# Kernel tuning notes

Measured on AMD Instinct MI355X. Metric: run time of the kernel, lower is better.

Reference implementation:

```python
import math
import jax
import jax.numpy as jnp
from jax import lax
import numpy as np

D_MODEL = 2048
BATCH = 4
SEQ = 4096
DEPTH = 2

GRID_W = 64
CTX_LEN = 256
N_EVEN = (DEPTH + 1) // 2
N_ODD = DEPTH // 2
N_MOD = 6
Q_BLOCK = 128
ROPE_THETA = 10000.0
EPS = 1e-6

MLA_HEADS = 8
MLA_Q_RANK = 512
MLA_KV_RANK = 512
MLA_NOPE = 128
MLA_ROPE = 64
MLA_V = 128
MLA_QK = MLA_NOPE + MLA_ROPE
GDN_HEADS = 8
GDN_DK = 128
GDN_DV = 128
GDN_CONV = 5
GDN_CHUNK = 64
GDN_QKV = GDN_HEADS * (2 * GDN_DK + GDN_DV)
DIFF_HEADS = 8
DIFF_D = 64
DIFF_DV = 2 * DIFF_D
GLA_HEADS = 4
GLA_DK = 128
GLA_DV = 256
GLA_GATE_RANK = 16
GLA_GATE_NORM = 16.0
GLA_CHUNK = 64
GLA_SUB = 16
FFN_HIDDEN = -(-8 * D_MODEL // (3 * 256)) * 256

AB_SPLITS = (MLA_Q_RANK, MLA_KV_RANK, MLA_ROPE, GDN_QKV, GDN_HEADS * GDN_DV, 2 * GDN_HEADS, 2 * GDN_HEADS)
CD_SPLITS = (DIFF_HEADS * 2 * DIFF_D, DIFF_HEADS * 2 * DIFF_D, DIFF_HEADS * DIFF_DV,
             GLA_HEADS * GLA_DK, GLA_HEADS * GLA_DK, GLA_HEADS * GLA_DV, GLA_HEADS * GLA_DV, 2 * GLA_GATE_RANK)
AB_IN = sum(AB_SPLITS)
CD_IN = sum(CD_SPLITS)
AB_OUT = MLA_HEADS * MLA_V + GDN_HEADS * GDN_DV
CD_OUT = DIFF_HEADS * DIFF_DV + GLA_HEADS * GLA_DV


def rms_norm(x, g):
    xf = x.astype(jnp.float32)
    y = xf * lax.rsqrt(jnp.mean(xf * xf, axis=-1, keepdims=True) + EPS)
    return (y * g.astype(jnp.float32)).astype(x.dtype)


def l2_norm(x):
    xf = x.astype(jnp.float32)
    return (xf * lax.rsqrt(jnp.sum(xf * xf, axis=-1, keepdims=True) + EPS)).astype(x.dtype)


def split_cols(z, sizes):
    return jnp.split(z, np.cumsum(sizes)[:-1].tolist(), axis=-1)


def to_heads(a, n, d):
    return a.reshape(a.shape[:2] + (n, d))


def flat_heads(a):
    return a.reshape(a.shape[:2] + (-1,))


def modulate(x, g, shift, scale):
    return rms_norm(x, g) * (1 + scale) + shift


def swiglu(h, w_gate, w_up, w_down):
    return (jax.nn.silu(h @ w_gate) * (h @ w_up)) @ w_down


def axial_rope_tables(n_tokens, rot_dim):
    rows = n_tokens // GRID_W
    row = jnp.repeat(jnp.arange(rows, dtype=jnp.float32), GRID_W)
    col = jnp.tile(jnp.arange(GRID_W, dtype=jnp.float32), rows)
    axis_dim = rot_dim // 2
    inv_freq = ROPE_THETA ** (-jnp.arange(0, axis_dim, 2, dtype=jnp.float32) / axis_dim)
    ang_r = row[:, None] * inv_freq[None, :]
    ang_c = col[:, None] * inv_freq[None, :]
    return jnp.cos(ang_r), jnp.sin(ang_r), jnp.cos(ang_c), jnp.sin(ang_c)


def _rotate_half(x, cos, sin):
    x1, x2 = jnp.split(x, 2, axis=-1)
    return jnp.concatenate([x1 * cos - x2 * sin, x2 * cos + x1 * sin], axis=-1)


def apply_axial_rope(x, tabs):
    cos_r, sin_r, cos_c, sin_c = tabs
    shape = (1, x.shape[1]) + (1,) * (x.ndim - 3) + (cos_r.shape[-1],)
    xr, xc = jnp.split(x, 2, axis=-1)
    return jnp.concatenate([
        _rotate_half(xr, cos_r.reshape(shape).astype(x.dtype), sin_r.reshape(shape).astype(x.dtype)),
        _rotate_half(xc, cos_c.reshape(shape).astype(x.dtype), sin_c.reshape(shape).astype(x.dtype))], axis=-1)


def sweep_query_blocks(fn, *qs):
    bsz, t = qs[0].shape[:2]
    nb = t // Q_BLOCK
    blocks = tuple(jnp.moveaxis(q.reshape((bsz, nb, Q_BLOCK) + q.shape[2:]), 1, 0) for q in qs)
    out = lax.map(lambda blk: fn(*blk), blocks)
    out = jnp.moveaxis(out, 0, 1)
    return out.reshape((bsz, t) + out.shape[3:])


def softmax_attention(q, k, v, scale):
    def block(qb):
        s = jnp.einsum('bqhd,bkhd->bhqk', qb, k).astype(jnp.float32) * scale
        p = jax.nn.softmax(s, axis=-1).astype(v.dtype)
        return jnp.einsum('bhqk,bkhd->bqhd', p, v)
    return sweep_query_blocks(block, q)


def differential_attention(q, k, v, lam, scale):
    def block(qb):
        s = jnp.einsum('bqhmd,bkhmd->bhmqk', qb, k).astype(jnp.float32) * scale
        p = jax.nn.softmax(s, axis=-1)
        a = (p[:, :, 0] - lam * p[:, :, 1]).astype(v.dtype)
        return jnp.einsum('bhqk,bkhd->bqhd', a, v)
    return sweep_query_blocks(block, q)


def depthwise_conv_centred(x, w):
    taps, ch = w.shape
    pad = taps // 2
    return lax.conv_general_dilated(x, w[:, None, :].astype(x.dtype), window_strides=(1,), padding=[(pad, pad)],
                                    dimension_numbers=('NWC', 'WIO', 'NWC'), feature_group_count=ch)


def gated_delta_chunked(q, k, v, g, beta, s0, with_output):
    bsz, t, h, dk = k.shape
    dv = v.shape[-1]
    c = GDN_CHUNK
    n = t // c
    f32 = jnp.float32

    def chunks(a):
        a = a.astype(f32).reshape((bsz, n, c, h) + a.shape[3:])
        return jnp.moveaxis(a, 3, 1)

    kc, vc, gc, bc = chunks(k), chunks(v), chunks(g), chunks(beta)
    gcum = jnp.cumsum(gc, axis=-1)
    idx = jnp.arange(c)
    incl = idx[:, None] >= idx[None, :]
    strict = idx[:, None] > idx[None, :]
    decay = jnp.where(incl, jnp.exp(jnp.where(incl, gcum[..., :, None] - gcum[..., None, :], 0.0)), 0.0)
    kb = kc * bc[..., None]
    lower = jnp.where(strict, jnp.einsum('bhnid,bhnjd->bhnij', kb, kc) * decay, 0.0)
    rhs = jnp.concatenate([vc * bc[..., None], kb * jnp.exp(gcum)[..., None]], axis=-1)
    sol = lax.linalg.triangular_solve(lower + jnp.eye(c, dtype=f32), rhs, left_side=True, lower=True,
                                      unit_diagonal=True)
    u, w = sol[..., :dv], sol[..., dv:]
    g_last = gcum[..., -1]
    k_end = kc * jnp.exp(g_last[..., None] - gcum)[..., None]
    xs = (u, w, k_end, jnp.exp(g_last))
    if with_output:
        qc = chunks(q)
        qk = jnp.where(incl, jnp.einsum('bhnid,bhnjd->bhnij', qc, kc) * decay, 0.0)
        xs = xs + (qc * jnp.exp(gcum)[..., None], qk)
    xs = tuple(jnp.moveaxis(a, 2, 0) for a in xs)

    def step(state, inp):
        u_n, w_n, kend_n, dl_n = inp[:4]
        v_new = u_n - jnp.einsum('bhcd,bhde->bhce', w_n, state)
        new_state = state * dl_n[..., None, None] + jnp.einsum('bhcd,bhce->bhde', kend_n, v_new)
        if not with_output:
            return new_state, None
        qd_n, qk_n = inp[4:]
        out = jnp.einsum('bhcd,bhde->bhce', qd_n, state) + jnp.einsum('bhij,bhje->bhie', qk_n, v_new)
        return new_state, out

    final, out = lax.scan(step, s0, xs)
    if not with_output:
        return None, final
    out = jnp.moveaxis(jnp.moveaxis(out, 0, 2), 1, 3).reshape(bsz, t, h, dv)
    return out, final


def gla_chunked(q, k, v, glog, s0, with_output):
    bsz, t, h, dk = k.shape
    dv = v.shape[-1]
    c, sub = GLA_CHUNK, GLA_SUB
    n, ns = t // c, c // sub
    f32 = jnp.float32

    def chunks(a):
        return a.astype(f32).reshape(bsz, n, c, h, a.shape[-1]).transpose(1, 0, 3, 2, 4)

    earlier = jnp.arange(c)[None, :] < (jnp.arange(ns) * sub)[:, None]
    tril = jnp.arange(sub)[:, None] >= jnp.arange(sub)[None, :]
    xs = (chunks(k), chunks(v), chunks(glog)) + ((chunks(q),) if with_output else ())

    def step(state, inp):
        k_n, v_n, g_n = inp[:3]
        cum = jnp.cumsum(g_n, axis=-2)
        last = cum[:, :, -1, :]
        new_state = state * jnp.exp(last)[..., None] + jnp.einsum(
            'bhcd,bhce->bhde', k_n * jnp.exp(last[:, :, None, :] - cum), v_n)
        if not with_output:
            return new_state, None
        q_n = inp[3]
        out = jnp.einsum('bhcd,bhde->bhce', q_n * jnp.exp(cum), state)
        cs = cum.reshape(bsz, h, ns, sub, dk)
        qs = q_n.reshape(bsz, h, ns, sub, dk)
        ks = k_n.reshape(bsz, h, ns, sub, dk)
        vs = v_n.reshape(bsz, h, ns, sub, dv)
        ref = jnp.concatenate([jnp.zeros_like(cs[:, :, :1, 0]), cs[:, :, :-1, -1]], axis=2)
        q_ref = qs * jnp.exp(cs - ref[:, :, :, None, :])
        k_ref = jnp.where(earlier[..., None],
                          jnp.exp(jnp.minimum(ref[:, :, :, None, :] - cum[:, :, None, :, :], 0.0)), 0.0) * k_n[:, :, None]
        a_cross = jnp.einsum('bhsid,bhsjd->bhsij', q_ref, k_ref)
        dec = jnp.where(tril[..., None], jnp.exp(jnp.minimum(cs[..., :, None, :] - cs[..., None, :, :], 0.0)), 0.0)
        a_local = jnp.einsum('bhsid,bhsjd,bhsijd->bhsij', qs, ks, dec)
        local = jnp.einsum('bhsij,bhje->bhsie', a_cross, v_n) + jnp.einsum('bhsij,bhsje->bhsie', a_local, vs)
        return new_state, out + local.reshape(bsz, h, c, dv)

    final, out = lax.scan(step, s0, xs)
    if not with_output:
        return None, final
    return out.transpose(1, 0, 3, 2, 4).reshape(bsz, t, h, dv), final


def _direction_inputs(stream, d):
    shared, per_dir = stream
    seq = tuple(shared) + tuple(p[:, :, d] for p in per_dir)
    return seq if d == 0 else tuple(jnp.flip(a, axis=1) for a in seq)


def bidirectional_scan(scan_fn, lat, ctx, state_shape, need_ctx):
    outs_l, outs_c = [], []
    for d in range(2):
        out_c, state_c = scan_fn(*_direction_inputs(ctx, d), jnp.zeros(state_shape, jnp.float32), need_ctx)
        out_l, _ = scan_fn(*_direction_inputs(lat, d), state_c, True)
        if d == 1:
            out_l = jnp.flip(out_l, axis=1)
            out_c = jnp.flip(out_c, axis=1) if need_ctx else None
        outs_l.append(out_l)
        outs_c.append(out_c)
    return outs_l[0] + outs_l[1], (outs_c[0] + outs_c[1] if need_ctx else None)


def mla_queries(q_a, q_a_norm, w_uq, q_norm, tabs):
# ... rest of the reference not shown
```

## Files before the change

### kernel.hip

```cpp
#include <hip/hip_runtime.h>
#include <hip/hip_cooperative_groups.h>
#include <cstdio>
#include <cstdint>
namespace cg = cooperative_groups;

#define DEVI __device__ __forceinline__
typedef unsigned short bf16_t;
typedef short bf16x8 __attribute__((ext_vector_type(8)));
typedef short bf16x4 __attribute__((ext_vector_type(4)));
typedef float f32x4 __attribute__((ext_vector_type(4)));
typedef float f32x2 __attribute__((ext_vector_type(2)));
typedef unsigned u32x4 __attribute__((ext_vector_type(4)));
typedef unsigned u32x2 __attribute__((ext_vector_type(2)));
typedef __bf16 bfv2 __attribute__((ext_vector_type(2)));

constexpr int D = 2048, NB = 4, SEQ = 4096, CTX = 256, TPB = SEQ + CTX  , NT = NB * TPB  ;
constexpr int NCH = TPB / 64;
constexpr int FFN = 5632;
constexpr int AB_IN = 5216, AB_INP = 5376, CD_IN = 6176, CD_INP = 6400;
constexpr int MODN = 6 * D;
constexpr int LDH = 2112, LDZ0 = 5440, LDZ1 = 6464, LDG = 5696, LDW = 2112, LDW5 = 576, LDWF = 5696, LDK = 1600, LDQA = 576, TPS = 4416;
constexpr float EPS = 1e-6f;
constexpr float LOG2E = 1.4426950408889634f;

// ... 198 lines not shown
#pragma unroll
    for (int i = 0; i < 4; ++i) {
      unsigned ow = offW[i], ox = offX[i];
      asm volatile("" : "+v"(ow), "+v"(ox));
      __builtin_amdgcn_global_load_lds((const unsigned*)(wk + ow), (unsigned*)(shm + buf * STAGE_B + wid * 1024 + i * 8192), 16, 0, 0);
      __builtin_amdgcn_global_load_lds((const unsigned*)(xk + ox), (unsigned*)(shm + buf * STAGE_B + TILE_B + wid * 1024 + i * 8192), 16, 0, 0);
    }
  };
  int L = blockIdx.x;
  if (L >= nunits) return;
  int n0, m0, kt0, ntk;
  decode(L, n0, m0, kt0, ntk);
  int b0 = 0;
  stage(0, n0, m0, kt0);
  asm volatile("s_waitcnt vmcnt(0)" ::: "memory");
  __syncthreads();
  while (true) {
    const int Ln = L + gridDim.x;
    const bool has_next = Ln < nunits;
    int n1 = 0, m1 = 0, kt1 = 0, ntk1 = 0;
    if (has_next) decode(Ln, n1, m1, kt1, ntk1);
    f32x4 acc[8][4];
#pragma unroll
    for (int i = 0; i < 8; ++i)
#pragma unroll
      for (int j = 0; j < 4; ++j) acc[i][j] = (f32x4){0.f, 0.f, 0.f, 0.f};
    for (int t = 0; t < ntk; ++t) {
      const int cur = (b0 + t) & 1;
      const bool st_own = t + 1 < ntk, st_next = !st_own && has_next;
      if (wid < 4) {
        if (st_own) stage(cur ^ 1, n0, m0, kt0 + t + 1);
        else if (st_next) stage(cur ^ 1, n1, m1, kt1);
      }
      const char* SAp = shm + cur * STAGE_B + wr * (16 * 1024) + lds_lo;
      const char* SBp = shm + cur * STAGE_B + TILE_B + wc * (8 * 1024) + lds_lo;
#pragma unroll
      for (int ks = 0; ks < 2; ++ks) {
        const int kx = (wid >> 2) ? (1 - 2 * ks) * 1024 : 0;
        bf16x8 At[8], Bf[4];
#pragma unroll
        for (int m = 0; m < 8; ++m) At[m] = *(const bf16x8*)(SAp + (2 * m + ks) * 1024 + kx);
#pragma unroll
        for (int n = 0; n < 4; ++n) Bf[n] = *(const bf16x8*)(SBp + (2 * n + ks) * 1024 + kx);
#pragma unroll
        for (int m = 0; m < 8; ++m)
#pragma unroll
          for (int n = 0; n < 4; ++n) acc[m][n] = mfma16(At[m], Bf[n], acc[m][n]);
        __builtin_amdgcn_sched_barrier(0);
        if (ks == 0 && wid >= 4) {
          if (st_own) stage(cur ^ 1, n0, m0, kt0 + t + 1);
          else if (st_next) stage(cur ^ 1, n1, m1, kt1);
        }
      }
      asm volatile("s_waitcnt vmcnt(0)" ::: "memory");
      __syncthreads();
    }
    epi(acc, n0 + wr * 128, m0 + wc * 64, fr, fq, (MODE == 2 && L >= nfull) ? ((L - nfull) & 7) : -1);
    if (!has_next) break;
    b0 = (b0 + ntk) & 1; L = Ln; n0 = n1; m0 = m1; kt0 = kt1; ntk = ntk1;
  }
}

DEVI void cvt_tile(int sw, const float* __restrict__ src, int ldn, int Nvalid, bf16_t* __restrict__ dst, int ldk, int kt, int nt, int rmul, int roff, float* sm) {
  const int tid = VT;
  const int k0 = kt * 64, n0 = nt * 64;
  vbar(sm);
  {
    const int n4 = (tid & 15) * 4, n = n0 + n4;
    f32x4 v[4];
#pragma unroll
    for (int i = 0; i < 4; ++i) {
      const int kk = (tid >> 4) + 16 * i;
      v[i] = (n < Nvalid) ? *(const f32x4*)(src + (size_t)(k0 + kk) * ldn + n) : (f32x4){0.f, 0.f, 0.f, 0.f};
    }
#pragma unroll
    for (int i = 0; i < 4; ++i) {
      const int kk = (tid >> 4) + 16 * i;
#pragma unroll
      for (int jj = 0; jj < 4; ++jj) sm[(n4 + jj) * 65 + kk] = v[i][jj];
    }
  }
  vbar(sm);
  {
    int nn = tid >> 2, kq = tid & 3, n = n0 + nn;
    int drow = (n >> 4) * rmul + roff + (n & 15);
    const float* s = sm + nn * 65 + kq * 16;
    u32x4 a = {pk2(s[0], s[1]), pk2(s[2], s[3]), pk2(s[4], s[5]), pk2(s[6], s[7])};
    u32x4 b = {pk2(s[8], s[9]), pk2(s[10], s[11]), pk2(s[12], s[13]), pk2(s[14], s[15])};
    bf16_t* d = dst + (size_t)drow * ldk + k0 + kq * 16;
    *(u32x4*)d = a; *(u32x4*)(d + 8) = b;
  }
}
DEVI bool cvt_try(int sw, int& idx, const float* src, int N, int Npad, bf16_t* dst, int K, int ldk, int rmul, int roff, float* sm) {
  int kts = K >> 6, n = kts * (Npad >> 6);
  if (idx < n) { cvt_tile(sw, src, N, N, dst, ldk, idx % kts, idx / kts, rmul, roff, sm); return true; }
  idx -= n; return false;
}
DEVI void cvt_ffn(int sw, const P& p, int layer, int idx, float* sm) {
  bf16_t* gu = (bf16_t*)(p.ws + OFF_R2 + RF_GU); bf16_t* dn = (bf16_t*)(p.ws + OFF_R2 + RF_D);
  if (cvt_try(sw, idx, p.ffn_w_gate + (size_t)layer * D * FFN, FFN, FFN, gu, D, LDW, 32, 0, sm)) return;
  if (cvt_try(sw, idx, p.ffn_w_up + (size_t)layer * D * FFN, FFN, FFN, gu, D, LDW, 32, 16, sm)) return;
  cvt_try(sw, idx, p.ffn_w_down + (size_t)layer * FFN * D, D, D, dn, FFN, LDWF, 16, 0, sm);
}
constexpr int CVT_FFN_ITEMS = 3 * (D / 64) * (FFN / 64);
constexpr int CVT_MIX0_ITEMS = 32 * 84 + 8 * 24 + 8 * 32 + 32 * 32;
constexpr int CVT_MIX1_ITEMS = 32 * 100 + 32 * 32;
DEVI void cvt_mix0(int sw, const P& p, int idx, float* sm) {
  bf16_t* w = (bf16_t*)(p.ws + OFF_WMIX);
  if (cvt_try(sw, idx, p.ab_w_in, AB_IN, AB_INP, w + WM_IN, D, LDW, 16, 0, sm)) return;
  if (cvt_try(sw, idx, p.mla_w_uq, 1536, 1536, w + WM_UQ, 512, LDW5, 16, 0, sm)) return;
  if (cvt_try(sw, idx, p.mla_w_ukv, 2048, 2048, w + WM_UKV, 512, LDW5, 16, 0, sm)) return;
  cvt_try(sw, idx, p.ab_w_out, D, D, w + WM_OUT, D, LDW, 16, 0, sm);
}
DEVI void cvt_mix1(int sw, const P& p, int idx, float* sm) {
  bf16_t* w = (bf16_t*)(p.ws + OFF_WMIX);
  if (cvt_try(sw, idx, p.cd_w_in, CD_IN, CD_INP, w + WM_IN, D, LDW, 16, 0, sm)) return;
  cvt_try(sw, idx, p.cd_w_out, D, D, w + WM_OUT, D, LDW, 16, 0, sm);
}

DEVI void ada_item(int sw, const P& p, int item, float* sm) {
  const int tid = VT;
  const int l = item / 96, cb = item % 96;
  float* sc = sm;
  float* red = sm + 5 * 2048;
  vbar(sm);
  for (int i = tid; i < 5 * 2048; i += 256) {
    int s5 = i >> 11, k = i & 2047;
    float v = s5 < 4 ? p.c[s5 * D + k] : p.c_ctx[k];
    sc[i] = silu_f(v);
  }
  vbar(sm);
  const int ct = tid & 31, kg = tid >> 5;
  const float* w = p.ada_w + ((size_t)l * D + kg * 256) * MODN + cb * 128 + ct * 4;
  f32x4 a0 = {0.f, 0.f, 0.f, 0.f}, a1 = a0, a2 = a0, a3 = a0, a4 = a0;
#pragma unroll 16
  for (int k = 0; k < 256; ++k) {
    const f32x4 wv = *(const f32x4*)(w + (size_t)k * MODN);
    const int kk = kg * 256 + k;
    a0 += sc[kk] * wv; a1 += sc[2048 + kk] * wv; a2 += sc[4096 + kk] * wv; a3 += sc[6144 + kk] * wv; a4 += sc[8192 + kk] * wv;
  }
  *(f32x4*)(red + (kg * 5 + 0) * 128 + ct * 4) = a0; *(f32x4*)(red + (kg * 5 + 1) * 128 + ct * 4) = a1; *(f32x4*)(red + (kg * 5 + 2) * 128 + ct * 4) = a2;
  *(f32x4*)(red + (kg * 5 + 3) * 128 + ct * 4) = a3; *(f32x4*)(red + (kg * 5 + 4) * 128 + ct * 4) = a4;
  vbar(sm);
  for (int i = tid; i < 5 * 128; i += 256) {
    int s5 = i >> 7, cc = i & 127;
    float v = 0.f;
#pragma unroll
    for (int g = 0; g < 8; ++g) v += red[(g * 5 + s5) * 128 + cc];
    int n = cb * 128 + cc;
    ((float*)(p.ws + OFF_MOD))[((size_t)l * 5 + s5) * MODN + n] = v + p.ada_b[(size_t)l * MODN + n];
  }
}

DEVI void modulate_phase(int sw, const P& p, const float* g, const float* modl, int shift_i, int scale_i, bf16_t* H, const float* part = nullptr, const float* gate_ctx = nullptr, bool from_input = false, bool skip_ctx = false) {
  const int lane = VT & 63;
  const int gw = (blockIdx.x * 2 + (sw >> 2)) * 4 + (sw & 3), nw = gridDim.x * 8;
  for (int r = gw; r < NT; r += nw) {
    if (skip_ctx && (r % TPB) < CTX) continue;
    const float* xr = xrow(p, r);
    if (from_input) { const int bb = r / TPB, qq = r - bb * TPB; xr = qq < CTX ? p.ctx + (size_t)(bb * CTX + qq) * D : p.x + (size_t)(bb * SEQ + qq - CTX) * D; }
    const float* mb = modl + (size_t)modidx(r) * MODN;
    f32x4 v[8]; float ss = 0.f;
#pragma unroll
    for (int i = 0; i < 8; ++i) v[i] = *(const f32x4*)(xr + i * 256 + lane * 4);
    if (part && modidx(r) == 4) {
      const int cr = (r / TPB) * CTX + (r % TPB);
#pragma unroll
      for (int i = 0; i < 8; ++i) {
        f32x4 sacc = {0.f, 0.f, 0.f, 0.f};
#pragma unroll
        for (int ks = 0; ks < 8; ++ks) sacc += *(const f32x4*)(part + ((size_t)(ks * (NB * CTX) + cr)) * D + i * 256 + lane * 4);
        v[i] += *(const f32x4*)(gate_ctx + i * 256 + lane * 4) * sacc;
        *(f32x4*)(xrow(p, r) + i * 256 + lane * 4) = v[i];
      }
    }
    if (from_input) {
      float* xw = xrow(p, r);
#pragma unroll
      for (int i = 0; i < 8; ++i) *(f32x4*)(xw + i * 256 + lane * 4) = v[i];
    }
#pragma unroll
    for (int i = 0; i < 8; ++i) ss += v[i][0] * v[i][0] + v[i][1] * v[i][1] + v[i][2] * v[i][2] + v[i][3] * v[i][3];
    ss = wave_sum(ss);
    float rs = rsqrtf(ss * (1.f / D) + EPS);
#pragma unroll
    for (int i = 0; i < 8; ++i) {
      int cidx = i * 256 + lane * 4;
      f32x4 gg = *(const f32x4*)(g + cidx), sh = *(const f32x4*)(mb + shift_i * D + cidx), sc = *(const f32x4*)(mb + scale_i * D + cidx);
      f32x4 y;
#pragma unroll
      for (int j = 0; j < 4; ++j) y[j] = v[i][j] * rs * gg[j] * (1.f + sc[j]) + sh[j];
      *(u32x2*)(H + (size_t)r * LDH + cidx) = pack4(y);
    }
  }
}

template <int DQK>
DEVI void attn256_item(int sw, const bf16_t* __restrict__ Q, int ldq, const bf16_t* __restrict__ Kp, int ldk, const bf16_t* __restrict__ Vt,
                       bf16_t* __restrict__ O, int ldo, int nkeys, float negB, char* shm) {
  constexpr int KS = DQK / 32, KCH = DQK / 8, KBYTES = 64 * DQK * 2, STG = KBYTES + 16384, NKI = (64 * KCH) / 512;
  const int wid = sw, lane = lane_id(), fr = lane & 15, fq = lane >> 4, rsw = (fr >> 1) & 7;
  unsigned offK[NKI], offV[2];
#pragma unroll
  for (int i = 0; i < NKI; ++i) {
    const int q = (wid * NKI + i) * 64 + lane, row = q / KCH, cp = q - row * KCH;
    const int c = (cp & ~7) | ((cp & 7) ^ ((row >> 1) & 7));
    offK[i] = (unsigned)(row * ldk + c * 8) * 2u;
  }
#pragma unroll
  for (int i = 0; i < 2; ++i) {
    const int q = (wid * 2 + i) * 64 + lane, row = q >> 3, cp = q & 7;
    const int c = cp ^ ((row >> 1) & 7);
    offV[i] = (unsigned)(row * TPS + c * 8) * 2u;
  }
  auto stage = [&](int buf, int k0) {
    const char* kb = (const char*)(Kp + (size_t)k0 * ldk);
    const char* vb = (const char*)(Vt + k0);
#pragma unroll
    for (int i = 0; i < NKI; ++i) {
      unsigned o = offK[i]; asm volatile("" : "+v"(o));
      __builtin_amdgcn_global_load_lds((const unsigned*)(kb + o), (unsigned*)(shm + buf * STG + (wid * NKI + i) * 1024), 16, 0, 0);
    }
#pragma unroll
    for (int i = 0; i < 2; ++i) {
      unsigned o = offV[i]; asm volatile("" : "+v"(o));
      __builtin_amdgcn_global_load_lds((const unsigned*)(vb + o), (unsigned*)(shm + buf * STG + KBYTES + (wid * 2 + i) * 1024), 16, 0, 0);
    }
  };
  bf16x8 qf[2][KS];
#pragma unroll
  for (int nt = 0; nt < 2; ++nt)
#pragma unroll
    for (int ks = 0; ks < KS; ++ks) qf[nt][ks] = *(const bf16x8*)(Q + (size_t)(wid * 32 + nt * 16 + fr) * ldq + ks * 32 + fq * 8);
  f32x4 o[8][2];
#pragma unroll
  for (int i = 0; i < 8; ++i) { o[i][0] = (f32x4){0.f, 0.f, 0.f, 0.f}; o[i][1] = (f32x4){0.f, 0.f, 0.f, 0.f}; }
  float l_[2] = {0.f, 0.f};
  const int ntile = nkeys >> 6;
  __syncthreads();
  stage(0, 0);
  asm volatile("s_waitcnt vmcnt(0)" ::: "memory");
  __syncthreads();
  for (int t = 0; t < ntile; ++t) {
    const int cur = t & 1;
    if (wid < 4 && t + 1 < ntile) stage(cur ^ 1, (t + 1) * 64);
    const bf16_t* Ks = (const bf16_t*)(shm + cur * STG);
    const char* Vs = shm + cur * STG + KBYTES;
#pragma unroll
    for (int half = 0; half < 2; ++half) {
      f32x4 s[2][2];
#pragma unroll
      for (int i = 0; i < 2; ++i) { s[i][0] = (f32x4){negB, negB, negB, negB}; s[i][1] = (f32x4){negB, negB, negB, negB}; }
#pragma unroll
      for (int ks = 0; ks < KS; ++ks)
#pragma unroll
        for (int kt = 0; kt < 2; ++kt) {
          const int krow = half * 32 + 8 * (fr >> 2) + 4 * kt + (fr & 3);
          const int ksw = (krow >> 1) & 7;
          bf16x8 kf = *(const bf16x8*)(Ks + krow * DQK + ((((ks * 4 + fq) & ~7) | (((ks * 4 + fq) & 7) ^ ksw)) * 8));
          s[kt][0] = mfma16(kf, qf[0][ks], s[kt][0]);
          s[kt][1] = mfma16(kf, qf[1][ks], s[kt][1]);
        }
      bf16x8 pf[2];
#pragma unroll
      for (int nt = 0; nt < 2; ++nt) {
        float rs = 0.f;
#pragma unroll
        for (int kt = 0; kt < 2; ++kt)
#pragma unroll
          for (int j = 0; j < 4; ++j) { float pv = __builtin_amdgcn_exp2f(s[kt][nt][j]); s[kt][nt][j] = pv; rs += pv; }
        l_[nt] += rs;
        pf[nt] = pack8(s[0][nt], s[1][nt]);
      }
#pragma unroll
      for (int dt = 0; dt < 8; ++dt) {
        bf16x8 vf = *(const bf16x8*)(Vs + (dt * 16 + fr) * 128 + (((half * 4 + fq) ^ rsw) * 16));
        o[dt][0] = mfma16(vf, pf[0], o[dt][0]);
        o[dt][1] = mfma16(vf, pf[1], o[dt][1]);
      }
      if (half == 0 && wid >= 4 && t + 1 < ntile) stage(cur ^ 1, (t + 1) * 64);
    }
    asm volatile("s_waitcnt vmcnt(0)" ::: "memory");
    __syncthreads();
  }
#pragma unroll
  for (int nt = 0; nt < 2; ++nt) {
    float l = l_[nt];
    l += __shfl_xor(l, 16); l += __shfl_xor(l, 32);
    float inv = 1.f / l;
#pragma unroll
    for (int dt = 0; dt < 8; ++dt) {
      f32x4 v = o[dt][nt] * inv;
      *(u32x2*)(O + (size_t)(wid * 32 + nt * 16 + fr) * ldo + dt * 16 + fq * 4) = pack4(v);
    }
  }
}

DEVI void prep0_norm512(int sw, const P& p, int item) {
  const int lane = lane_id();
  const int w0 = (item * 4 + (sw & 3)) * 8;
  u32x4 u[8];
#pragma unroll
  for (int q = 0; q < 8; ++q) { int w = w0 + q, r = w >> 1, which = w & 1; u[q] = *(const u32x4*)((const bf16_t*)(p.ws + OFF_Z) + (size_t)r * LDZ0 + which * 512 + lane * 8); }
#pragma unroll
  for (int q = 0; q < 8; ++q) {
    int w = w0 + q, r = w >> 1, which = w & 1;
    float v[8] = {bflo(u[q][0]), bfhi(u[q][0]), bflo(u[q][1]), bfhi(u[q][1]), bflo(u[q][2]), bfhi(u[q][2]), bflo(u[q][3]), bfhi(u[q][3])};
    float ss = 0.f;
#pragma unroll
    for (int j = 0; j < 8; ++j) ss += v[j] * v[j];
    ss = wave_sum(ss);
// ... 409 lines not shown
      if (GDN) S[dt] *= f_last[0];
      else S[dt] *= *(const f32x4*)(el + dt * 16 + fq * 4);
#pragma unroll
      for (int kk = 0; kk < 2; ++kk) S[dt] = mfma16(ldsperm(kend, dt * 16 + fr, 72, kk, fq), vop[kk], S[dt]);
    }
  }
}

DEVI void fin0_rec(int sw, const P& p, int item) {
  const int lane = lane_id();
  const int w0 = (item * 4 + (sw & 3)) * 8;
  const int r = w0 >> 3;
  const bf16_t* r0 = (const bf16_t*)(p.ws + OFF_H) + (size_t)r * 1024 + lane * 2;
  const bf16_t* zz = (const bf16_t*)(p.ws + OFF_Z) + (size_t)r * LDZ0 + 4160 + lane * 2;
  unsigned u0[8], u1[8], uz[8];
#pragma unroll
  for (int h = 0; h < 8; ++h) { u0[h] = *(const unsigned*)(r0 + h * 128); u1[h] = *(const unsigned*)(r0 + (size_t)NT * 1024 + h * 128); uz[h] = *(const unsigned*)(zz + h * 128); }
  const float n0 = p.gdn_out_norm[lane * 2], n1 = p.gdn_out_norm[lane * 2 + 1];
#pragma unroll
  for (int h = 0; h < 8; ++h) {
    float a = bflo(u0[h]) + bflo(u1[h]), b = bfhi(u0[h]) + bfhi(u1[h]);
    float ss = wave_sum(a * a + b * b);
    float rs = rsqrtf(ss * (1.f / 128.f) + EPS);
    float oa = a * rs * n0 * silu_f(bflo(uz[h])), ob = b * rs * n1 * silu_f(bfhi(uz[h]));
    *(unsigned*)((bf16_t*)(p.ws + OFF_MIX) + (size_t)r * LDH + 1024 + h * 128 + lane * 2) = pk2(oa, ob);
  }
}

DEVI void prep1_qk(int sw, const P& p, int item) {
  const int lane = lane_id();
  const int w = item * 4 + (sw & 3);
  const int which = w & 1, r = w >> 1;
  bf16_t* q = (bf16_t*)(p.ws + OFF_Z) + (size_t)r * LDZ1 + which * 1024;
  float a[16];
#pragma unroll
  for (int hm = 0; hm < 16; ++hm) a[hm] = bf2f(q[hm * 64 + lane]);
  const float* gn = which ? p.diff_k_norm : p.diff_q_norm;
  const float g0 = gn[lane], g1 = gn[64 + lane];
  const int pp = r % TPB;
#pragma unroll
  for (int hm = 0; hm < 16; ++hm) {
    float ss = wave_sum(a[hm] * a[hm]);
    float rs = rsqrtf(ss * (1.f / 64.f) + EPS);
    float x = a[hm] * rs * ((hm & 1) ? g1 : g0);
    if (pp >= CTX) x = rope64(x, lane, pp - CTX);
    if (which == 0) x *= 0.125f * LOG2E;
    q[hm * 64 + lane] = f2bf(x);
  }
}
DEVI void gla_pre(int sw, const P& p, int item, char* smraw) {
  const int tid = VT, lane = tid & 63, wid = tid >> 6, fr = lane & 15, fq = lane >> 4;
  const int mc = item % NCH; int t = item / NCH;
  const int dir = t & 1, bh = t >> 1, h = bh & 3, b = bh >> 2;
  const int p0 = mc * 64;
  char* R2 = p.ws + OFF_R2;
  float* cum = (float*)smraw;
  float* lr = cum + 64 * 129;
  float* last = lr + 64 * 16;
  bf16_t* QS = (bf16_t*)(last + 128);
  bf16_t* KS = QS + 64 * 136;
  const bf16_t* z = (const bf16_t*)(p.ws + OFF_Z) + (size_t)(b * TPB + p0) * LDZ1;
  vbar(smraw);
#pragma unroll
  for (int i = tid; i < 64 * 16; i += 256) lr[i] = ((const float*)(R2 + R1_GATES))[(size_t)(b * TPB + p0 + (i >> 4)) * 32 + dir * 16 + (i & 15)];
  vbar(smraw);
  {
    const int d = tid & 127, half = tid >> 7;
    float w2[16];
#pragma unroll
    for (int rr = 0; rr < 16; ++rr) w2[rr] = p.gla_gate_w2[((size_t)dir * 16 + rr) * 512 + h * 128 + d];
    const float b2 = p.gla_gate_b2[dir * 512 + h * 128 + d];
#pragma unroll 4
    for (int i = 0; i < 32; ++i) {
      int c = half * 32 + i;
      float lg = b2;
#pragma unroll
      for (int rr = 0; rr < 16; ++rr) lg += lr[c * 16 + rr] * w2[rr];
      float ls = fminf(lg, 0.f) - __logf(1.f + __expf(-fabsf(lg)));
      cum[c * 129 + d] = ls * (1.f / 16.f);
    }
  }
  vbar(smraw);
  if (tid < 128) {
    float cv[64];
#pragma unroll
    for (int i = 0; i < 64; ++i) cv[i] = cum[(dir ? 63 - i : i) * 129 + tid];
    float run = 0.f;
#pragma unroll
    for (int i = 0; i < 64; ++i) { run += cv[i]; cum[(dir ? 63 - i : i) * 129 + tid] = run; }
    last[tid] = run;
    ((float*)(R2 + R1_EL))[(size_t)item * 128 + tid] = __expf(run);
  }
  vbar(smraw);
  {
    bf16_t* qg = (bf16_t*)(R2 + R1_QG) + ((size_t)(bh * 2 + dir) * TPB + p0) * 128;
#pragma unroll
    for (int i = tid; i < 64 * 64; i += 256) {
      int c = i >> 6, d = (i & 63) * 2;
      unsigned uq = *(const unsigned*)(z + (size_t)c * LDZ1 + 3072 + h * 128 + d);
      unsigned uk = *(const unsigned*)(z + (size_t)c * LDZ1 + 3584 + h * 128 + d);
      float c0 = cum[c * 129 + d], c1 = cum[c * 129 + d + 1];
      unsigned oq = pk2(bflo(uq) * 0.08838834764831845f * __expf(c0), bfhi(uq) * 0.08838834764831845f * __expf(c1));
      unsigned ok = pk2(bflo(uk) * __expf(-c0), bfhi(uk) * __expf(-c1));
      *(unsigned*)(QS + c * 136 + d) = oq;
      *(unsigned*)(KS + c * 136 + d) = ok;
      *(unsigned*)(qg + (size_t)c * 128 + d) = oq;
    }
    {
      const int d = tid >> 1, half = tid & 1;
      const float ld = last[d];
      float y[32];
#pragma unroll
      for (int i = 0; i < 32; ++i) {
        int c = half * 32 + i;
        y[i] = bf2f(z[(size_t)c * LDZ1 + 3584 + h * 128 + d]) * __expf(ld - cum[c * 129 + d]);
      }
      vbar(smraw);
      put_T((bf16_t*)smraw, d, half, y);
      vbar(smraw);
      store_T(sw, (const bf16_t*)smraw, (bf16_t*)(R2 + R1_KGT) + ((size_t)(bh * 2 + dir) * 128) * TPS + p0);
    }
  }
  {
    const int it = wid, i = it * 16 + fr;
    bf16x8 bq[4];
#pragma unroll
    for (int s = 0; s < 4; ++s) bq[s] = *(const bf16x8*)(QS + i * 136 + s * 32 + fq * 8);
    bf16_t* am = (bf16_t*)(R2 + R1_AM) + (size_t)item * 4096;
#pragma unroll
    for (int jt = 0; jt < 4; ++jt) {
      f32x4 a = {0.f, 0.f, 0.f, 0.f};
#pragma unroll
      for (int s = 0; s < 4; ++s) a = mfma16(*(const bf16x8*)(KS + (jt * 16 + fr) * 136 + s * 32 + fq * 8), bq[s], a);
#pragma unroll
      for (int jj = 0; jj < 4; ++jj) {
        int j = jt * 16 + fq * 4 + jj;
        bool incl = dir ? (j >= i) : (j <= i);
        a[jj] = incl ? a[jj] : 0.f;
      }
      *(u32x2*)(am + i * 64 + jt * 16 + fq * 4) = pack4(a);
    }
  }
  if (dir == 0) {
    const bf16_t* src = z + 4096 + h * 256;
    bf16_t* dst = (bf16_t*)(R2 + R1_VTG) + ((size_t)bh * 256) * TPS + p0;
    transpose64x128(sw, src, LDZ1, dst, smraw);
    transpose64x128(sw, src + 128, LDZ1, dst + (size_t)128 * TPS, smraw);
  }
}
constexpr float LAM_INIT = 0.35550906759096927f;
DEVI void fin1(int sw, const P& p, int item) {
  const int lane = lane_id();
  const int r = item * 4 + (sw & 3);
  if ((r % TPB) < CTX) return;
  bf16_t* mix = (bf16_t*)(p.ws + OFF_MIX) + (size_t)r * LDH;
  const bf16_t* o = (const bf16_t*)(p.ws + OFF_H) + (size_t)r * LDH + lane * 2;
  const bf16_t* r0 = (const bf16_t*)(p.ws + OFF_R2 + R1_REC) + (size_t)r * 1024 + lane * 4;
  const bf16_t* zg = (const bf16_t*)(p.ws + OFF_Z) + (size_t)r * LDZ1 + 5120 + lane * 4;
  unsigned u1[8], u2[8];
  u32x2 a0[4], a1[4], ag[4];
#pragma unroll
  for (int h = 0; h < 8; ++h) { u1[h] = *(const unsigned*)(o + h * 256); u2[h] = *(const unsigned*)(o + h * 256 + 128); }
#pragma unroll
  for (int h = 0; h < 4; ++h) { a0[h] = *(const u32x2*)(r0 + h * 256); a1[h] = *(const u32x2*)(r0 + (size_t)NT * 1024 + h * 256); ag[h] = *(const u32x2*)(zg + h * 256); }
  float l01 = wave_sum(p.diff_lambda[lane] * p.diff_lambda[64 + lane]);
  float l23 = wave_sum(p.diff_lambda[128 + lane] * p.diff_lambda[192 + lane]);
  const float lam = __expf(l01) - __expf(l23) + LAM_INIT;
  const float s0 = p.diff_sub_norm[lane * 2], s1 = p.diff_sub_norm[lane * 2 + 1];
#pragma unroll
  for (int h = 0; h < 8; ++h) {
    float a = bflo(u1[h]) - lam * bflo(u2[h]), b = bfhi(u1[h]) - lam * bfhi(u2[h]);
    float ss = wave_sum(a * a + b * b);
    float rs = rsqrtf(ss * (1.f / 128.f) + EPS) * (1.f - LAM_INIT);
    *(unsigned*)(mix + h * 128 + lane * 2) = pk2(a * rs * s0, b * rs * s1);
  }
  const f32x4 gn = *(const f32x4*)(p.gla_out_norm + lane * 4);
#pragma unroll
  for (int h = 0; h < 4; ++h) {
    float v[4] = {bflo(a0[h][0]) + bflo(a1[h][0]), bfhi(a0[h][0]) + bfhi(a1[h][0]), bflo(a0[h][1]) + bflo(a1[h][1]), bfhi(a0[h][1]) + bfhi(a1[h][1])};
    float ss = wave_sum(v[0] * v[0] + v[1] * v[1] + v[2] * v[2] + v[3] * v[3]);
    float rs = rsqrtf(ss * (1.f / 256.f) + EPS);
    float g[4] = {bflo(ag[h][0]), bfhi(ag[h][0]), bflo(ag[h][1]), bfhi(ag[h][1])};
    f32x4 ov;
#pragma unroll
    for (int q = 0; q < 4; ++q) ov[q] = v[q] * rs * gn[q] * silu_f(g[q]);
    *(u32x2*)(mix + 1024 + h * 256 + lane * 4) = pack4(ov);
  }
}

DEVI int fetch_item(int sw, int* ctr, char* slot) {
  __syncthreads();
  if (sw == 0 && lane_id() == 0) *(volatile int*)slot = atomicAdd(ctr, 1);
  __syncthreads();
  return __builtin_amdgcn_readfirstlane(*(volatile int*)slot);
}
constexpr int SMEM_HALF = 75776;
constexpr int SMEM_BYTES = 2 * SMEM_HALF;
constexpr int NPHASE = 21;

__global__ void __launch_bounds__(512, 2) mega(P p, int ph0, int ph1) {
  __shared__ __attribute__((aligned(1024))) char smem_all[SMEM_BYTES];
  cg::grid_group grid = cg::this_grid();
#ifdef PH_LO
  ph0 = PH_LO; ph1 = PH_HI;
#endif
  const int sw = __builtin_amdgcn_readfirstlane(threadIdx.x >> 6);
  const int vb = sw >> 2;
  const int G = gridDim.x * 2, bid = blockIdx.x * 2 + vb;
  char* smem = smem_all + vb * SMEM_HALF;
  char* ws = p.ws;
  char* R2 = ws + OFF_R2;
  bf16_t* wmix = (bf16_t*)(ws + OFF_WMIX);
  bf16_t* Hb = (bf16_t*)(ws + OFF_H);
  bf16_t* MIXb = (bf16_t*)(ws + OFF_MIX);
  bf16_t* Zb = (bf16_t*)(ws + OFF_Z);
  const float* mod0 = (const float*)(ws + OFF_MOD);
  const float* mod1 = mod0 + 5 * MODN;

  if (ph0 <= 0 && 0 < ph1) {
    if (lane_id() == 0 && (sw & 3) == 0) *(volatile unsigned*)(smem + VB_CTR_OFF) = 0u;
    __syncthreads();
    {
        for (int it = bid; it < 96 + CVT_MIX0_ITEMS; it += G) {
          if (it < 96) ada_item(sw, p, it, (float*)smem);
          else cvt_mix0(sw, p, it - 96, (float*)smem);
        }
        if (blockIdx.x == 0 && sw == 0 && lane_id() < 16) ((int*)(ws + OFF_CTR))[lane_id()] = 0;
      }
    if (0 + 1 < ph1) grid.sync();
  }
  if (ph0 <= 1 && 1 < ph1) {
    modulate_phase(sw, p, p.norm_mix_g, mod0, 0, 1, Hb, nullptr, nullptr, true);
    if (1 + 1 < ph1) grid.sync();
  }
  if (ph0 <= 2 && 2 < ph1) {
    {
        EpiStore e{Zb, LDZ0, (float*)(R2 + R_GATES), 5184};
        gemm256_phase<0>(sw, wmix + WM_IN, LDW, Hb, LDH, D, AB_INP / 256, smem_all, e);
      }
    if (2 + 1 < ph1) grid.sync();
  }
  if (ph0 <= 3 && 3 < ph1) {
    if (lane_id() == 0 && (sw & 3) == 0) *(volatile unsigned*)(smem + VB_CTR_OFF) = 0u;
    __syncthreads();
    {
        for (int it = bid; it < 8704 + 1088; it += G) {
          if (it < 8704) prep0_gdn(sw, p, (it & ~3) | ((it + (it >> 9)) & 3), (float*)smem);
          else prep0_norm512(sw, p, it - 8704);
        }
      }
    if (3 + 1 < ph1) grid.sync();
  }
  if (ph0 <= 4 && 4 < ph1) {
    {
        EpiStore eq{(bf16_t*)(R2 + R_QUP), 1536, nullptr, 0};
        gemm256_phase<0>(sw, wmix + WM_UQ, LDW5, Hb, LDQA, 512, 6, smem_all, eq);
        EpiStore ek{MIXb, LDH, nullptr, 0};
        gemm256_phase<0>(sw, wmix + WM_UKV, LDW5, Hb + (size_t)NT * LDQA, LDQA, 512, 8, smem_all, ek);
      }
    if (4 + 1 < ph1) grid.sync();
  }
  if (ph0 <= 5 && 5 < ph1) {
    if (lane_id() == 0 && (sw & 3) == 0) *(volatile unsigned*)(smem + VB_CTR_OFF) = 0u;
    __syncthreads();
    {
        const int nq = NT * 8 / 4 / 8;
        for (int it = bid; it < 4352 + 2176 + 2 * nq; it += G) {
          if (it < 4352) gdn_pre(sw, p, it, smem);
          else if (it < 4352 + 2176) {
            int t = it - 4352; int mc = t % NCH; int bh = t / NCH; int b = bh >> 3, h = bh & 7;
            transpose64x128(sw, MIXb + (size_t)(b * TPB + mc * 64) * LDH + h * 256 + 128, LDH,
                            (bf16_t*)(R2 + R_VT) + ((size_t)bh * 128) * TPS + mc * 64, smem);
          } else if (it < 4352 + 2176 + nq) prep0_q(sw, p, it - 4352 - 2176);
          else prep0_k(sw, p, it - 4352 - 2176 - nq);
        }
      }
    if (5 + 1 < ph1) grid.sync();
  }
  if (ph0 <= 6 && 6 < ph1) {
    {
        int* ctr = (int*)(ws + OFF_CTR) + (ph0 == 6 ? 2 : 0);
        char* slot = smem_all + SMEM_BYTES - 16;
        while (true) {
          const int it = fetch_item(sw, ctr, slot);
          if (it >= 608 + 48) break;
          if (it >= 608) {
            if (lane_id() == 0 && (sw & 3) == 0) *(volatile unsigned*)(smem + VB_CTR_OFF) = 0u;
            __syncthreads();
            ada_item(sw, p, 96 + 2 * (it - 608) + vb, (float*)smem);
            continue;
          }
          if (it < 64) scan_chain<true>(sw, p, 2 * it + vb, smem);
          else {
            int bh, prow, nkeys;
            if (it < 576) { const int t = it - 64; bh = t >> 4; prow = CTX + (t & 15) * 256; nkeys = TPB; }
            else { bh = it - 576; prow = 0; nkeys = CTX; }
            const int b = bh >> 3, h = bh & 7;
            const size_t r0 = (size_t)b * TPB + prow;
            float gq = 0.f, gk = 0.f;
            for (int i = lane_id(); i < 192; i += 64) { gq = fmaxf(gq, fabsf(p.mla_q_norm[i])); gk = fmaxf(gk, fabsf(p.mla_k_norm[i])); }
#pragma unroll
            for (int o2 = 32; o2 > 0; o2 >>= 1) { gq = fmaxf(gq, __shfl_xor(gq, o2)); gk = fmaxf(gk, __shfl_xor(gk, o2)); }
            const float negB = -(0.07216878364870322f * LOG2E * 192.f) * gq * gk;
            attn256_item<192>(sw, (const bf16_t*)(R2 + R_QUP) + r0 * 1536 + h * 192, 1536,
                              (const bf16_t*)(R2 + R_K) + (size_t)b * TPB * LDK + h * 192, LDK,
                              (const bf16_t*)(R2 + R_VT) + ((size_t)bh * 128) * TPS,
                              MIXb + r0 * LDH + h * 128, LDH, nkeys, negB, smem_all);
          }
        }
      }
    if (6 + 1 < ph1) grid.sync();
  }
  if (ph0 <= 7 && 7 < ph1) {
    if (lane_id() == 0 && (sw & 3) == 0) *(volatile unsigned*)(smem + VB_CTR_OFF) = 0u;
    __syncthreads();
    {
        const int nf = NT * 8 / 4 / 8;
        for (int it = bid; it < CVT_FFN_ITEMS + nf; it += G) {
          if (it < CVT_FFN_ITEMS) cvt_ffn(sw, p, 0, it, (float*)smem);
          else fin0_rec(sw, p, it - CVT_FFN_ITEMS);
        }
      }
    if (7 + 1 < ph1) grid.sync();
  }
  if (ph0 <= 8 && 8 < ph1) {
    {
        EpiResid e{p.out, (float*)(ws + OFF_CTXRES), mod0 + 2 * D, (float*)(R2 + R_PART)};
        gemm256_phase<2>(sw, wmix + WM_OUT, LDW, MIXb, LDH, D, 8, smem_all, e);
      }
    if (8 + 1 < ph1) grid.sync();
  }
  if (ph0 <= 9 && 9 < ph1) {
    if (lane_id() == 0 && (sw & 3) == 0) *(volatile unsigned*)(smem + VB_CTR_OFF) = 0u;
    __syncthreads();
    {
        modulate_phase(sw, p, p.norm_ffn_g, mod0, 3, 4, Hb, (const float*)(R2 + R_PART), mod0 + 4 * MODN + 2 * D);
        for (int it = bid; it < CVT_MIX1_ITEMS; it += G) cvt_mix1(sw, p, it, (float*)smem);
      }
    if (9 + 1 < ph1) grid.sync();
  }
  if (ph0 <= 10 && 10 < ph1) {
    {
        EpiSwiglu e{Zb};
        gemm256_phase<0>(sw, (const bf16_t*)(R2 + RF_GU), LDW, Hb, LDH, D, 44, smem_all, e);
      }
    if (10 + 1 < ph1) grid.sync();
  }
  if (ph0 <= 11 && 11 < ph1) {
    {
        EpiResid e{p.out, (float*)(ws + OFF_CTXRES), mod0 + 5 * D, (float*)(R2 + R_PART)};
        gemm256_phase<2>(sw, (const bf16_t*)(R2 + RF_D), LDWF, Zb, LDG, FFN, 8, smem_all, e);
      }
    if (11 + 1 < ph1) grid.sync();
  }
  if (ph0 <= 12 && 12 < ph1) {
    modulate_phase(sw, p, p.norm_mix_g + D, mod1, 0, 1, Hb, (const float*)(R2 + R_PART), mod0 + 4 * MODN + 5 * D);
    if (12 + 1 < ph1) grid.sync();
  }
  if (ph0 <= 13 && 13 < ph1) {
    {
        EpiStore e{Zb, LDZ1, (float*)(R2 + R1_GATES), 6144};
        gemm256_phase<0>(sw, wmix + WM_IN, LDW, Hb, LDH, D, CD_INP / 256, smem_all, e);
      }
    if (13 + 1 < ph1) grid.sync();
  }
  if (ph0 <= 14 && 14 < ph1) {
    if (lane_id() == 0 && (sw & 3) == 0) *(volatile unsigned*)(smem + VB_CTR_OFF) = 0u;
    __syncthreads();
    {
        const int nqk = NT * 2 / 4;
        for (int it = bid; it < 2176 + 2176 + nqk; it += G) {
          if (it < 2176) gla_pre(sw, p, it, smem);
          else if (it < 4352) {
            int t = it - 2176; int mc = t % NCH; int bh = t / NCH; int b = bh >> 3, h = bh & 7;
            transpose64x128(sw, Zb + (size_t)(b * TPB + mc * 64) * LDZ1 + 2048 + h * 128, LDZ1,
                            (bf16_t*)(R2 + R1_VT) + ((size_t)bh * 128) * TPS + mc * 64, smem);
          } else prep1_qk(sw, p, it - 4352);
        }
      }
    if (14 + 1 < ph1) grid.sync();
  }
  if (ph0 <= 15 && 15 < ph1) {
    {
        int* ctr = (int*)(ws + OFF_CTR) + (ph0 == 15 ? 3 : 1);
        char* slot = smem_all + SMEM_BYTES - 16;
        while (true) {
          const int it = fetch_item(sw, ctr, slot);
          if (it >= 64 + 1024) break;
          if (it < 64) scan_chain<false>(sw, p, 2 * it + vb, smem);
          else {
            const int t = it - 64, qb = t & 15, bhm = t >> 4, b = bhm >> 4, hm = bhm & 15;
            const size_t r0 = (size_t)b * TPB + CTX + qb * 256;
            float gq = 0.f, gk = 0.f;
            for (int i = lane_id(); i < 128; i += 64) { gq = fmaxf(gq, fabsf(p.diff_q_norm[i])); gk = fmaxf(gk, fabsf(p.diff_k_norm[i])); }
#pragma unroll
            for (int o2 = 32; o2 > 0; o2 >>= 1) { gq = fmaxf(gq, __shfl_xor(gq, o2)); gk = fmaxf(gk, __shfl_xor(gk, o2)); }
            const float negB = -(0.125f * LOG2E * 64.f) * gq * gk;
            attn256_item<64>(sw, Zb + r0 * LDZ1 + hm * 64, LDZ1,
                             Zb + (size_t)b * TPB * LDZ1 + 1024 + hm * 64, LDZ1,
                             (const bf16_t*)(R2 + R1_VT) + ((size_t)(b * 8 + (hm >> 1)) * 128) * TPS,
                             Hb + r0 * LDH + hm * 128, LDH, TPB, negB, smem_all);
          }
        }
      }
    if (15 + 1 < ph1) grid.sync();
  }
  if (ph0 <= 16 && 16 < ph1) {
    if (lane_id() == 0 && (sw & 3) == 0) *(volatile unsigned*)(smem + VB_CTR_OFF) = 0u;
    __syncthreads();
    {
        const int nf = NT / 4;
        for (int it = bid; it < CVT_FFN_ITEMS + nf; it += G) {
          if (it < CVT_FFN_ITEMS) cvt_ffn(sw, p, 1, it, (float*)smem);
          else fin1(sw, p, it - CVT_FFN_ITEMS);
        }
      }
    if (16 + 1 < ph1) grid.sync();
  }
  if (ph0 <= 17 && 17 < ph1) {
    {
        EpiResid e{p.out, (float*)(ws + OFF_CTXRES), mod1 + 2 * D, nullptr};
        gemm256_phase<1>(sw, wmix + WM_OUT, LDW, MIXb, LDH, D, 8, smem_all, e);
      }
    if (17 + 1 < ph1) grid.sync();
  }
  if (ph0 <= 18 && 18 < ph1) {
    modulate_phase(sw, p, p.norm_ffn_g + D, mod1, 3, 4, Hb, nullptr, nullptr, false, true);
    if (18 + 1 < ph1) grid.sync();
  }
  if (ph0 <= 19 && 19 < ph1) {
    {
        EpiSwiglu e{Zb};
        gemm256_phase<1>(sw, (const bf16_t*)(R2 + RF_GU), LDW, Hb, LDH, D, 44, smem_all, e);
      }
    if (19 + 1 < ph1) grid.sync();
  }
  if (ph0 <= 20 && 20 < ph1) {
    {
        EpiResid e{p.out, (float*)(ws + OFF_CTXRES), mod1 + 5 * D, nullptr};
        gemm256_phase<1>(sw, (const bf16_t*)(R2 + RF_D), LDWF, Zb, LDG, FFN, 8, smem_all, e);
      }
  }
  if (ph0 <= 21 && 21 < ph1) { for (int it = bid; it < 128; it += G) scan_chain<true>(sw, p, it, smem); }
  if (ph0 <= 23 && 23 < ph1) { for (int it = bid; it < 128; it += G) scan_chain<false>(sw, p, it, smem); }
}

extern "C" void kernel_launch(void* const* d_in, const int* in_sizes, int n_in, void* d_out, int out_size, void* d_ws, size_t ws_size, hipStream_t stream) {
  static int grid_blocks = 0;
  if (!grid_blocks) {
    int dev = 0, cus = 0, per_cu = 0;
    hipGetDevice(&dev);
    hipDeviceGetAttribute(&cus, hipDeviceAttributeMultiprocessorCount, dev);
    hipOccupancyMaxActiveBlocksPerMultiprocessor(&per_cu, mega, 512, 0);
    if (per_cu > 1) per_cu = 1;
    if (per_cu < 1) per_cu = 1;
    grid_blocks = cus * per_cu;
    grid_blocks -= grid_blocks % 8;
  }
  if (ws_size < WS_NEED) { fprintf(stderr, "workspace too small: %zu < %zu\n", ws_size, (size_t)WS_NEED); return; }
  P p{};
  const float** pp = (const float**)&p;
  for (int i = 0; i < 32; ++i) pp[i] = (const float*)d_in[i];
  p.out = (float*)d_out;
  p.ws = (char*)d_ws;
#ifndef PROBE_PHASE
  int ph0 = 0, ph1 = NPHASE;
  void* args[] = {&p, &ph0, &ph1};
  hipError_t e = hipLaunchCooperativeKernel((void*)mega, dim3(grid_blocks), dim3(512), args, 0, stream);
  if (e != hipSuccess) fprintf(stderr, "cooperative launch failed: %s (grid %d)\n", hipGetErrorString(e), grid_blocks);
#else
  int segs[3][2] = {{0, PROBE_AFTER + 1}, {PROBE_PHASE, PROBE_PHASE + 1}, {PROBE_AFTER + 1, NPHASE}};
  for (int s = 0; s < 3; ++s) {
    void* args[] = {&p, &segs[s][0], &segs[s][1]};
    hipError_t e = hipLaunchCooperativeKernel((void*)mega, dim3(grid_blocks), dim3(512), args, 0, stream);
    if (e != hipSuccess) fprintf(stderr, "cooperative launch failed: %s (grid %d)\n", hipGetErrorString(e), grid_blocks);
  }
#endif
}
```

Baseline: 6.584 ms.

## Replace cooperative grid.sync with custom atomic barrier and rebalance ada work

```diff
diff --git a/kernel.hip b/kernel.hip
--- a/kernel.hip
+++ b/kernel.hip
@@ -374,11 +374,10 @@
   }
 }
 
-DEVI void modulate_phase(int sw, const P& p, const float* g, const float* modl, int shift_i, int scale_i, bf16_t* H, const float* part = nullptr, const float* gate_ctx = nullptr, bool from_input = false, bool skip_ctx = false) {
+DEVI void modulate_phase(int sw, const P& p, const float* g, const float* modl, int shift_i, int scale_i, bf16_t* H, const float* part = nullptr, const float* gate_ctx = nullptr, bool from_input = false) {
   const int lane = VT & 63;
   const int gw = (blockIdx.x * 2 + (sw >> 2)) * 4 + (sw & 3), nw = gridDim.x * 8;
   for (int r = gw; r < NT; r += nw) {
-    if (skip_ctx && (r % TPB) < CTX) continue;
     const float* xr = xrow(p, r);
     if (from_input) { const int bb = r / TPB, qq = r - bb * TPB; xr = qq < CTX ? p.ctx + (size_t)(bb * CTX + qq) * D : p.x + (size_t)(bb * SEQ + qq - CTX) * D; }
     const float* mb = modl + (size_t)modidx(r) * MODN;
@@ -1094,7 +1093,6 @@
 DEVI void fin1(int sw, const P& p, int item) {
   const int lane = lane_id();
   const int r = item * 4 + (sw & 3);
-  if ((r % TPB) < CTX) return;
   bf16_t* mix = (bf16_t*)(p.ws + OFF_MIX) + (size_t)r * LDH;
   const bf16_t* o = (const bf16_t*)(p.ws + OFF_H) + (size_t)r * LDH + lane * 2;
   const bf16_t* r0 = (const bf16_t*)(p.ws + OFF_R2 + R1_REC) + (size_t)r * 1024 + lane * 4;
@@ -1135,6 +1133,17 @@
   if (sw == 0 && lane_id() == 0) *(volatile int*)slot = atomicAdd(ctr, 1);
   __syncthreads();
   return __builtin_amdgcn_readfirstlane(*(volatile int*)slot);
+}
+DEVI void gbar(int sw, unsigned* cnt, unsigned* gen, unsigned nblk, unsigned epoch) {
+  __syncthreads();
+  if (sw == 0 && lane_id() == 0) {
+    __threadfence();
+    const unsigned prev = __hip_atomic_fetch_add(cnt, 1u, __ATOMIC_RELAXED, __HIP_MEMORY_SCOPE_AGENT);
+    if (prev == epoch * nblk - 1u) __hip_atomic_store(gen, epoch, __ATOMIC_RELAXED, __HIP_MEMORY_SCOPE_AGENT);
+    else while (__hip_atomic_load(gen, __ATOMIC_RELAXED, __HIP_MEMORY_SCOPE_AGENT) < epoch) __builtin_amdgcn_s_sleep(2);
+    __threadfence();
+  }
+  __syncthreads();
 }
 constexpr int SMEM_HALF = 75776;
 constexpr int SMEM_BYTES = 2 * SMEM_HALF;
@@ -1150,6 +1159,9 @@
   const int vb = sw >> 2;
   const int G = gridDim.x * 2, bid = blockIdx.x * 2 + vb;
   char* smem = smem_all + vb * SMEM_HALF;
+  unsigned* gb_cnt = (unsigned*)(p.ws + OFF_CTR) + 256;
+  unsigned* gb_gen = (unsigned*)(p.ws + OFF_CTR) + 320;
+  unsigned epoch = 0;
   char* ws = p.ws;
   char* R2 = ws + OFF_R2;
   bf16_t* wmix = (bf16_t*)(ws + OFF_WMIX);
@@ -1163,24 +1175,25 @@
     if (lane_id() == 0 && (sw & 3) == 0) *(volatile unsigned*)(smem + VB_CTR_OFF) = 0u;
     __syncthreads();
     {
-        for (int it = bid; it < 96 + CVT_MIX0_ITEMS; it += G) {
-          if (it < 96) ada_item(sw, p, it, (float*)smem);
-          else cvt_mix0(sw, p, it - 96, (float*)smem);
+        for (int it = bid; it < 192 + CVT_MIX0_ITEMS; it += G) {
+          if (it < 192) ada_item(sw, p, it, (float*)smem);
+          else cvt_mix0(sw, p, it - 192, (float*)smem);
         }
         if (blockIdx.x == 0 && sw == 0 && lane_id() < 16) ((int*)(ws + OFF_CTR))[lane_id()] = 0;
+        if (blockIdx.x == 0 && sw == 0 && lane_id() < 2) ((unsigned*)(ws + OFF_CTR))[256 + 64 * lane_id()] = 0u;
       }
     if (0 + 1 < ph1) grid.sync();
   }
   if (ph0 <= 1 && 1 < ph1) {
     modulate_phase(sw, p, p.norm_mix_g, mod0, 0, 1, Hb, nullptr, nullptr, true);
-    if (1 + 1 < ph1) grid.sync();
+    if (1 + 1 < ph1) gbar(sw, gb_cnt, gb_gen, gridDim.x, ++epoch);
   }
   if (ph0 <= 2 && 2 < ph1) {
     {
         EpiStore e{Zb, LDZ0, (float*)(R2 + R_GATES), 5184};
         gemm256_phase<0>(sw, wmix + WM_IN, LDW, Hb, LDH, D, AB_INP / 256, smem_all, e);
       }
-    if (2 + 1 < ph1) grid.sync();
+    if (2 + 1 < ph1) gbar(sw, gb_cnt, gb_gen, gridDim.x, ++epoch);
   }
   if (ph0 <= 3 && 3 < ph1) {
     if (lane_id() == 0 && (sw & 3) == 0) *(volatile unsigned*)(smem + VB_CTR_OFF) = 0u;
@@ -1191,7 +1204,7 @@
           else prep0_norm512(sw, p, it - 8704);
         }
       }
-    if (3 + 1 < ph1) grid.sync();
+    if (3 + 1 < ph1) gbar(sw, gb_cnt, gb_gen, gridDim.x, ++epoch);
   }
   if (ph0 <= 4 && 4 < ph1) {
     {
@@ -1200,7 +1213,7 @@
         EpiStore ek{MIXb, LDH, nullptr, 0};
         gemm256_phase<0>(sw, wmix + WM_UKV, LDW5, Hb + (size_t)NT * LDQA, LDQA, 512, 8, smem_all, ek);
       }
-    if (4 + 1 < ph1) grid.sync();
+    if (4 + 1 < ph1) gbar(sw, gb_cnt, gb_gen, gridDim.x, ++epoch);
   }
   if (ph0 <= 5 && 5 < ph1) {
     if (lane_id() == 0 && (sw & 3) == 0) *(volatile unsigned*)(smem + VB_CTR_OFF) = 0u;
@@ -1217,7 +1230,7 @@
           else prep0_k(sw, p, it - 4352 - 2176 - nq);
         }
       }
-    if (5 + 1 < ph1) grid.sync();
+    if (5 + 1 < ph1) gbar(sw, gb_cnt, gb_gen, gridDim.x, ++epoch);
   }
   if (ph0 <= 6 && 6 < ph1) {
     {
@@ -1225,13 +1238,7 @@
         char* slot = smem_all + SMEM_BYTES - 16;
         while (true) {
           const int it = fetch_item(sw, ctr, slot);
-          if (it >= 608 + 48) break;
-          if (it >= 608) {
-            if (lane_id() == 0 && (sw & 3) == 0) *(volatile unsigned*)(smem + VB_CTR_OFF) = 0u;
-            __syncthreads();
-            ada_item(sw, p, 96 + 2 * (it - 608) + vb, (float*)smem);
-            continue;
-          }
+          if (it >= 608) break;
           if (it < 64) scan_chain<true>(sw, p, 2 * it + vb, smem);
           else {
             int bh, prow, nkeys;
@@ -1251,7 +1258,7 @@
           }
         }
       }
-    if (6 + 1 < ph1) grid.sync();
+    if (6 + 1 < ph1) gbar(sw, gb_cnt, gb_gen, gridDim.x, ++epoch);
   }
   if (ph0 <= 7 && 7 < ph1) {
     if (lane_id() == 0 && (sw & 3) == 0) *(volatile unsigned*)(smem + VB_CTR_OFF) = 0u;
@@ -1263,14 +1270,14 @@
           else fin0_rec(sw, p, it - CVT_FFN_ITEMS);
         }
       }
-    if (7 + 1 < ph1) grid.sync();
+    if (7 + 1 < ph1) gbar(sw, gb_cnt, gb_gen, gridDim.x, ++epoch);
   }
   if (ph0 <= 8 && 8 < ph1) {
     {
         EpiResid e{p.out, (float*)(ws + OFF_CTXRES), mod0 + 2 * D, (float*)(R2 + R_PART)};
         gemm256_phase<2>(sw, wmix + WM_OUT, LDW, MIXb, LDH, D, 8, smem_all, e);
       }
-    if (8 + 1 < ph1) grid.sync();
+    if (8 + 1 < ph1) gbar(sw, gb_cnt, gb_gen, gridDim.x, ++epoch);
   }
   if (ph0 <= 9 && 9 < ph1) {
     if (lane_id() == 0 && (sw & 3) == 0) *(volatile unsigned*)(smem + VB_CTR_OFF) = 0u;
@@ -1279,32 +1286,32 @@
         modulate_phase(sw, p, p.norm_ffn_g, mod0, 3, 4, Hb, (const float*)(R2 + R_PART), mod0 + 4 * MODN + 2 * D);
         for (int it = bid; it < CVT_MIX1_ITEMS; it += G) cvt_mix1(sw, p, it, (float*)smem);
       }
-    if (9 + 1 < ph1) grid.sync();
+    if (9 + 1 < ph1) gbar(sw, gb_cnt, gb_gen, gridDim.x, ++epoch);
   }
   if (ph0 <= 10 && 10 < ph1) {
     {
         EpiSwiglu e{Zb};
         gemm256_phase<0>(sw, (const bf16_t*)(R2 + RF_GU), LDW, Hb, LDH, D, 44, smem_all, e);
       }
-    if (10 + 1 < ph1) grid.sync();
+    if (10 + 1 < ph1) gbar(sw, gb_cnt, gb_gen, gridDim.x, ++epoch);
   }
   if (ph0 <= 11 && 11 < ph1) {
     {
         EpiResid e{p.out, (float*)(ws + OFF_CTXRES), mod0 + 5 * D, (float*)(R2 + R_PART)};
         gemm256_phase<2>(sw, (const bf16_t*)(R2 + RF_D), LDWF, Zb, LDG, FFN, 8, smem_all, e);
       }
-    if (11 + 1 < ph1) grid.sync();
+    if (11 + 1 < ph1) gbar(sw, gb_cnt, gb_gen, gridDim.x, ++epoch);
   }
   if (ph0 <= 12 && 12 < ph1) {
     modulate_phase(sw, p, p.norm_mix_g + D, mod1, 0, 1, Hb, (const float*)(R2 + R_PART), mod0 + 4 * MODN + 5 * D);
-    if (12 + 1 < ph1) grid.sync();
+    if (12 + 1 < ph1) gbar(sw, gb_cnt, gb_gen, gridDim.x, ++epoch);
   }
   if (ph0 <= 13 && 13 < ph1) {
     {
         EpiStore e{Zb, LDZ1, (float*)(R2 + R1_GATES), 6144};
         gemm256_phase<0>(sw, wmix + WM_IN, LDW, Hb, LDH, D, CD_INP / 256, smem_all, e);
       }
-    if (13 + 1 < ph1) grid.sync();
+    if (13 + 1 < ph1) gbar(sw, gb_cnt, gb_gen, gridDim.x, ++epoch);
   }
   if (ph0 <= 14 && 14 < ph1) {
     if (lane_id() == 0 && (sw & 3) == 0) *(volatile unsigned*)(smem + VB_CTR_OFF) = 0u;
@@ -1320,7 +1327,7 @@
           } else prep1_qk(sw, p, it - 4352);
         }
       }
-    if (14 + 1 < ph1) grid.sync();
+    if (14 + 1 < ph1) gbar(sw, gb_cnt, gb_gen, gridDim.x, ++epoch);
   }
   if (ph0 <= 15 && 15 < ph1) {
     {
@@ -1345,7 +1352,7 @@
           }
         }
       }
-    if (15 + 1 < ph1) grid.sync();
+    if (15 + 1 < ph1) gbar(sw, gb_cnt, gb_gen, gridDim.x, ++epoch);
   }
   if (ph0 <= 16 && 16 < ph1) {
     if (lane_id() == 0 && (sw & 3) == 0) *(volatile unsigned*)(smem + VB_CTR_OFF) = 0u;
@@ -1357,25 +1364,25 @@
           else fin1(sw, p, it - CVT_FFN_ITEMS);
         }
       }
-    if (16 + 1 < ph1) grid.sync();
+    if (16 + 1 < ph1) gbar(sw, gb_cnt, gb_gen, gridDim.x, ++epoch);
   }
   if (ph0 <= 17 && 17 < ph1) {
     {
         EpiResid e{p.out, (float*)(ws + OFF_CTXRES), mod1 + 2 * D, nullptr};
         gemm256_phase<1>(sw, wmix + WM_OUT, LDW, MIXb, LDH, D, 8, smem_all, e);
       }
-    if (17 + 1 < ph1) grid.sync();
+    if (17 + 1 < ph1) gbar(sw, gb_cnt, gb_gen, gridDim.x, ++epoch);
   }
   if (ph0 <= 18 && 18 < ph1) {
-    modulate_phase(sw, p, p.norm_ffn_g + D, mod1, 3, 4, Hb, nullptr, nullptr, false, true);
-    if (18 + 1 < ph1) grid.sync();
+    modulate_phase(sw, p, p.norm_ffn_g + D, mod1, 3, 4, Hb);
+    if (18 + 1 < ph1) gbar(sw, gb_cnt, gb_gen, gridDim.x, ++epoch);
   }
   if (ph0 <= 19 && 19 < ph1) {
     {
         EpiSwiglu e{Zb};
         gemm256_phase<1>(sw, (const bf16_t*)(R2 + RF_GU), LDW, Hb, LDH, D, 44, smem_all, e);
       }
-    if (19 + 1 < ph1) grid.sync();
+    if (19 + 1 < ph1) gbar(sw, gb_cnt, gb_gen, gridDim.x, ++epoch);
   }
   if (ph0 <= 20 && 20 < ph1) {
     {
```

Result: faster. 6.433 ms (-2.3%).
